# Optimization experiments

Measured on AMD Instinct MI355X. Metric: run time of the kernel, lower is better.

## Reference

```python
import math
import jax
import jax.numpy as jnp
from jax import lax

D_MODEL = 1024
BATCH = 4
SEQ = 8192
DEPTH = 4
DEC_BATCH = 16
DEC_SEQ = 32
PAST_LEN = 2048

CHUNK = 64
Q_BLOCK = 128
EPS = 1e-6
A_HEADS = 4
A_HEAD_DIM = 64
A_VDIM = 2 * A_HEAD_DIM
A_WIDTH = A_HEADS * A_VDIM
ROPE_DIM = A_HEAD_DIM // 4
ROPE_THETA = 500000.0
G_HEADS = 4
G_DK = 64
G_DV = 128
G_WIDTH = G_HEADS * G_DV
G_GATE_RANK = 16
G_GATE_TAU = 16.0
LRU_WIDTH = 512
LRU_BLOCKS = 8
LRU_BLOCK = LRU_WIDTH // LRU_BLOCKS
LRU_CONV = 4
LRU_C = 8.0
D_FF = 2816
FFN_CONV = 3
N_BRANCH = 3
PROJ_SPLITS = (2 * A_HEADS * A_HEAD_DIM, 2 * A_HEADS * A_HEAD_DIM, A_WIDTH, G_HEADS * G_DK, G_HEADS * G_DK, G_WIDTH, G_WIDTH, G_GATE_RANK, LRU_WIDTH, LRU_WIDTH)
PROJ_WIDTH = sum(PROJ_SPLITS)


def rmsnorm(x, g):
    xf = x.astype(jnp.float32)
    y = xf * lax.rsqrt(jnp.mean(xf * xf, axis=-1, keepdims=True) + EPS) * g.astype(jnp.float32)
    return y.astype(x.dtype)


def head_rmsnorm(o, g):
    return o * lax.rsqrt(jnp.mean(o * o, axis=-1, keepdims=True) + EPS) * g.astype(jnp.float32)


def split_cols(z, widths):
    outs = []
    start = 0
    for w in widths:
        outs.append(z[..., start:start + w])
        start += w
    return outs


def causal_dwconv(x, buf, w, b):
    width = w.shape[0]
    t = x.shape[1]
    xp = jnp.concatenate([buf.astype(x.dtype), x], axis=1)
    y = b
    for j in range(width):
        y = y + xp[:, j:j + t] * w[j]
    return y, xp[:, t:]


def rope(x, pos):
    half = ROPE_DIM // 2
    inv = ROPE_THETA ** (-jnp.arange(half, dtype=jnp.float32) / half)
    ang = pos[:, None] * inv[None, :]
    cos = jnp.cos(ang)[:, None, None, :]
    sin = jnp.sin(ang)[:, None, None, :]
    x1 = x[..., :half]
    x2 = x[..., half:ROPE_DIM]
    return jnp.concatenate([x1 * cos - x2 * sin, x2 * cos + x1 * sin, x[..., ROPE_DIM:]], axis=-1)


def diff_scores(q, k, v, mask, lam):
    s = jnp.einsum('bqhcd,bkhcd->bhcqk', q, k) * (A_HEAD_DIM ** -0.5)
    s = jnp.where(mask, s, -jnp.inf)
    p = jax.nn.softmax(s, axis=-1)
    p = p[:, :, 0] - lam * p[:, :, 1]
    return jnp.einsum('bhqk,bkhe->bqhe', p, v)


def diff_attention(q, k, v, q_pos, k_pos, lam):
    b, t, h, _, d = q.shape
    qc = q_pos // CHUNK
    kc = k_pos // CHUNK
    if t > Q_BLOCK and t % Q_BLOCK == 0:
        nb = t // Q_BLOCK
        qb = q.reshape(b, nb, Q_BLOCK, h, 2, d).swapaxes(0, 1)
        qcb = qc.reshape(nb, Q_BLOCK)

        def block(args):
            qi, qci = args
            return diff_scores(qi, k, v, kc[None, :] <= qci[:, None], lam)

        o = lax.map(block, (qb, qcb))
        return o.swapaxes(0, 1).reshape(b, t, h, v.shape[-1])
    return diff_scores(q, k, v, kc[None, :] <= qc[:, None], lam)


def gla_chunk(s0, q, k, v, la):
    L = q.shape[1]
    b_cum = jnp.cumsum(la, axis=1)
    inter = jnp.einsum('bthk,bhkv->bthv', q * jnp.exp(b_cum), s0)
    tri = jnp.tril(jnp.ones((L, L), dtype=bool))
    dif = b_cum[:, :, None] - b_cum[:, None, :]
    decay = jnp.exp(jnp.where(tri[None, :, :, None, None], dif, -jnp.inf))
    att = jnp.einsum('bthk,btshk,bshk->bhts', q, decay, k)
    intra = jnp.einsum('bhts,bshv->bthv', att, v)
    b_last = b_cum[:, -1]
    s_new = jnp.exp(b_last)[..., None] * s0 + jnp.einsum('bshk,bshv->bhkv', k * jnp.exp(b_last[:, None] - b_cum), v)
    return s_new, inter + intra


def gla(q, k, v, la, s0):
    b, t, h, _ = q.shape
    L = min(CHUNK, t)
    nc = t // L

    def to_blocks(a):
        return a.reshape(b, nc, L, h, a.shape[-1]).swapaxes(0, 1)

    def step(s, inp):
        qc, kc, vc, lc = inp
        return gla_chunk(s, qc, kc, vc, lc)

    s_fin, o = lax.scan(step, s0, (to_blocks(q), to_blocks(k), to_blocks(v), to_blocks(la)))
    return s_fin, o.swapaxes(0, 1).reshape(b, t, h, v.shape[-1])


def _lin_combine(e1, e2):
    a1, b1 = e1
    a2, b2 = e2
    return a1 * a2, a2 * b1 + b2


def rg_lru(xc, h0, wa, ba, wx, bx, lam):
    b, t, w = xc.shape
    xf = xc.astype(jnp.float32)
    xb = xf.reshape(b, t, LRU_BLOCKS, LRU_BLOCK)
    r = jax.nn.sigmoid(jnp.einsum('btni,nij->btnj', xb, wa.astype(jnp.float32)).reshape(b, t, w) + ba.astype(jnp.float32))
    i = jax.nn.sigmoid(jnp.einsum('btni,nij->btnj', xb, wx.astype(jnp.float32)).reshape(b, t, w) + bx.astype(jnp.float32))
    log_a = -LRU_C * r * jax.nn.softplus(-lam.astype(jnp.float32))
    a = jnp.exp(log_a)
    u = jnp.sqrt(-jnp.expm1(2.0 * log_a)) * (i * xf)
    a_cum, h_zero = lax.associative_scan(_lin_combine, (a, u), axis=1)
    h = a_cum * h0[:, None, :] + h_zero
    return h, h[:, -1]


def layer(x, l, k_past, v_past, s_gla, lru_buf, h_lru, ffn_buf, params):
    (norm_mix, w_in, lambda_qk, attn_subln, w_gla_gate2, b_gla_gate, gla_norm, lru_conv_w, lru_conv_b,
     lru_wa, lru_ba, lru_wx, lru_bx, lru_lambda, w_branch_attn, w_branch_gla, w_branch_lru, w_merge, b_merge,
     w_out, norm_ffn, w_ffn_gate, ffn_conv_w, ffn_conv_b, w_ffn_up, w_ffn_down) = params
    f32 = jnp.float32
    dt = x.dtype
    b, t, _ = x.shape
    p_len = k_past.shape[1]
    xn = rmsnorm(x, norm_mix)
    z = xn @ w_in
    aq, ak, av, gq, gk, gv, gr, ga, lx, lg = split_cols(z, PROJ_SPLITS)

    q_pos = p_len + jnp.arange(t, dtype=jnp.int32)
    k_pos = jnp.arange(p_len + t, dtype=jnp.int32)
    rp = q_pos.astype(f32)
    q = rope(aq.astype(f32).reshape(b, t, A_HEADS, 2, A_HEAD_DIM), rp)
    k = rope(ak.astype(f32).reshape(b, t, A_HEADS, 2, A_HEAD_DIM), rp)
    v = av.astype(f32).reshape(b, t, A_HEADS, A_VDIM)
    k_all = jnp.concatenate([k_past.astype(f32), k], axis=1)
    v_all = jnp.concatenate([v_past.astype(f32), v], axis=1)
    lam_init = 0.8 - 0.6 * math.exp(-0.3 * l)
    lq = lambda_qk.astype(f32)
    lam = jnp.exp(jnp.sum(lq[0] * lq[1])) - jnp.exp(jnp.sum(lq[2] * lq[3])) + lam_init
    o = diff_attention(q, k_all, v_all, q_pos, k_pos, lam)
    o = head_rmsnorm(o, attn_subln) * (1.0 - lam_init)
    y_attn = o.reshape(b, t, A_WIDTH).astype(dt) @ w_branch_attn

    gq_ = gq.astype(f32).reshape(b, t, G_HEADS, G_DK) * (G_DK ** -0.5)
    gk_ = gk.astype(f32).reshape(b, t, G_HEADS, G_DK)
    gv_ = gv.astype(f32).reshape(b, t, G_HEADS, G_DV)
    la = jax.nn.log_sigmoid((ga @ w_gla_gate2 + b_gla_gate).astype(f32)).reshape(b, t, G_HEADS, G_DK) / G_GATE_TAU
    s_new, go = gla(gq_, gk_, gv_, la, s_gla.astype(f32))
    go = head_rmsnorm(go, gla_norm) * jax.nn.silu(gr.astype(f32).reshape(b, t, G_HEADS, G_DV))
    y_gla = go.reshape(b, t, G_WIDTH).astype(dt) @ w_branch_gla

    xc, lru_buf_new = causal_dwconv(lx, lru_buf, lru_conv_w, lru_conv_b)
    h, h_last = rg_lru(xc, h_lru.astype(f32), lru_wa, lru_ba, lru_wx, lru_bx, lru_lambda)
    y_lru = (h * jax.nn.gelu(lg.astype(f32))).astype(dt) @ w_branch_lru

    g = jax.nn.sigmoid((xn @ w_merge + b_merge).astype(f32)).reshape(b, t, N_BRANCH, D_MODEL)
    merged = g[:, :, 0] * y_attn.astype(f32) + g[:, :, 1] * y_gla.astype(f32) + g[:, :, 2] * y_lru.astype(f32)
    x = x + merged.astype(dt) @ w_out

    hn = rmsnorm(x, norm_ffn)
    gu = hn @ w_ffn_gate
    gc, ffn_buf_new = causal_dwconv(gu, ffn_buf, ffn_conv_w, ffn_conv_b)
    f = jax.nn.gelu(gc.astype(f32)) * (hn @ w_ffn_up).astype(f32)
    x = x + f.astype(dt) @ w_ffn_down
    return x, (k.astype(dt), v.astype(dt), s_new.astype(dt), lru_buf_new, h_last.astype(dt), ffn_buf_new)


def trunk(x, cache_k, cache_v, st_gla, st_lru_conv, st_lru_h, st_ffn_conv, layer_params, norm_final):
    outs = [[], [], [], [], [], []]
    for l in range(DEPTH):
        p = tuple(w[l] for w in layer_params)
        x, new = layer(x, l, cache_k[l], cache_v[l], st_gla[l], st_lru_conv[l], st_lru_h[l], st_ffn_conv[l], p)
        for lst, a in zip(outs, new):
            lst.append(a)
    y = rmsnorm(x, norm_final)
    return y, [jnp.stack(lst) for lst in outs]


def setup_inputs(seed: int = 0) -> dict:
    key = jax.random.key(seed)
    ks = iter(list(jax.random.split(key, 64)))
    f32 = jnp.float32

    def nrm(shape, scale):
        return jax.random.normal(next(ks), shape, f32) * scale

    def gain(shape):
        return 1.0 + nrm(shape, 0.02)

    u = jax.random.uniform(next(ks), (DEPTH, LRU_WIDTH), f32, 0.9, 0.999)
    base = u ** (1.0 / LRU_C)
    lru_lambda = jnp.log(base) - jnp.log1p(-base)
    return {
        'x_prompt': nrm((BATCH, SEQ, D_MODEL), 1.0),
        'x_sample': nrm((DEC_BATCH, DEC_SEQ, D_MODEL), 1.0),
        'cache_attn_k': nrm((DEPTH, DEC_BATCH, PAST_LEN, A_HEADS, 2, A_HEAD_DIM), 1.0),
        'cache_attn_v': nrm((DEPTH, DEC_BATCH, PAST_LEN, A_HEADS, A_VDIM), 1.0),
        'state_gla': nrm((DEPTH, DEC_BATCH, G_HEADS, G_DK, G_DV), 1.0),
        'state_lru_conv': nrm((DEPTH, DEC_BATCH, LRU_CONV - 1, LRU_WIDTH), 1.0),
        'state_lru_h': nrm((DEPTH, DEC_BATCH, LRU_WIDTH), 0.5),
        'state_ffn_conv': nrm((DEPTH, DEC_BATCH, FFN_CONV - 1, D_FF), 1.0),
        'norm_mix': gain((DEPTH, D_MODEL)),
        'w_in': nrm((DEPTH, D_MODEL, PROJ_WIDTH), D_MODEL ** -0.5),
        'lambda_qk': nrm((DEPTH, 4, A_HEAD_DIM), 0.1),
        'attn_subln': gain((DEPTH, A_VDIM)),
        'w_gla_gate2': nrm((DEPTH, G_GATE_RANK, G_HEADS * G_DK), G_GATE_RANK ** -0.5),
        'b_gla_gate': nrm((DEPTH, G_HEADS * G_DK), 0.01),
        'gla_norm': gain((DEPTH, G_DV)),
        'lru_conv_w': nrm((DEPTH, LRU_CONV, LRU_WIDTH), 0.5),
# ... rest of the reference not shown
```

## Files before the change

kernel.hip:

```cpp
#include <hip/hip_runtime.h>
#include <hip/hip_cooperative_groups.h>
#include <cstdio>
namespace cg = cooperative_groups;

#define DI __device__ __forceinline__
typedef unsigned short u16;
using bf16x8 = __attribute__((ext_vector_type(8))) short;
using f32x4 = __attribute__((ext_vector_type(4))) float;
using u32x4 = __attribute__((ext_vector_type(4))) unsigned;
#define MFMA16(a, b, c) __builtin_amdgcn_mfma_f32_16x16x32_bf16((a), (b), (c), 0, 0, 0)

constexpr int DM = 1024, PB = 4, PT = 8192, SBT = 16, STT = 32, PAST = 2048, NL = 4;
constexpr int MP = PB * PT, MS = SBT * STT, MT = MP + MS;
constexpr int SKP = 2112;
constexpr int SKV = PAST + STT;
constexpr int DFF = 2816, PW = 4112, PWP = 4224;
constexpr int NGI = PB * 4 * 128 + SBT * 4;
constexpr int NLC = MP / 64 + SBT;
constexpr float EPS = 1e-6f;
constexpr int LDK = 1088;

constexpr size_t W_IN = 0, W_MG = W_IN + (size_t)4096 * LDK, W_BR = W_MG + (size_t)3072 * LDK, W_OUT = W_BR + (size_t)3 * 1024 * 512,
                 W_FG = W_OUT + (size_t)1024 * 3072, W_FU = W_FG + (size_t)DFF * LDK, W_FD = W_FU + (size_t)DFF * LDK,
                 W_WA = W_FD + (size_t)1024 * DFF, W_WX = W_WA + 32768, W_LAYER = W_WX + 32768;

struct Params {
  const float* in[35];
  float* out;
  char* ws;
};

constexpr size_t al(size_t x) { return (x + 255) & ~(size_t)255; }
constexpr size_t O_WT = 0;
constexpr size_t O_ROPE = al(O_WT + W_LAYER * NL * 2);
constexpr size_t O_LAM = al(O_ROPE + 2 * 8192 * 8 * 4);
constexpr size_t O_XN = al(O_LAM + 256);
constexpr size_t O_REG = al(O_XN + (size_t)MT * LDK * 2);
constexpr size_t O_QB = O_REG;
constexpr size_t O_KB = al(O_QB + (size_t)MT * 512 * 2);
constexpr size_t O_KS = al(O_KB + (size_t)MP * 512 * 2);
constexpr size_t O_VT = al(O_KS + (size_t)SBT * SKP * 512 * 2);
constexpr size_t O_VTS = al(O_VT + (size_t)MP * 512 * 2);
constexpr size_t O_GQ = al(O_VTS + (size_t)SBT * SKP * 512 * 2);
constexpr size_t O_GK = al(O_GQ + (size_t)MT * 256 * 2);
constexpr size_t O_GV = al(O_GK + (size_t)MT * 256 * 2);
constexpr size_t O_GR = al(O_GV + (size_t)MT * 512 * 2);
constexpr size_t O_GA = al(O_GR + (size_t)MT * 512 * 2);
constexpr size_t O_LX = al(O_GA + (size_t)MT * 16 * 4);
constexpr size_t O_LG = al(O_LX + (size_t)MT * 512 * 4);
constexpr size_t O_KVT = al(O_LG + (size_t)MT * 512 * 2);
constexpr size_t O_DEC = al(O_KVT + (size_t)NGI * 8192 * 2);
constexpr size_t O_HL = al(O_DEC + (size_t)NGI * 64 * 4);
constexpr size_t O_PP = al(O_HL + (size_t)MT * 512 * 2);
constexpr size_t O_CA = al(O_PP + (size_t)MT * 512 * 2);
constexpr size_t O_CH = al(O_CA + (size_t)NLC * 512 * 4);
constexpr size_t O_HS = al(O_CH + (size_t)NLC * 512 * 4);
constexpr size_t O_OA = al(O_HS + (size_t)NLC * 512 * 4);
constexpr size_t O_OG = al(O_OA + (size_t)MT * 512 * 2);
constexpr size_t O_OL = al(O_OG + (size_t)MT * 512 * 2);
constexpr size_t O_END1 = al(O_OL + (size_t)MT * 512 * 2);
constexpr size_t O_YP = O_QB;
static_assert(O_YP + (size_t)MT * 3072 * 2 <= O_OA, "Y buffer overlaps live mixer outputs");
constexpr size_t O_GU = O_REG;
constexpr size_t O_FF = al(O_GU + (size_t)MT * DFF * 2);
constexpr size_t O_END2 = al(O_FF + (size_t)MT * DFF * 2);
constexpr size_t WS_NEED = O_END1 > O_END2 ? O_END1 : O_END2;

constexpr size_t Y_P = 0, Y_S = Y_P + (size_t)MP * 1024, K_P = Y_S + (size_t)MS * 1024, V_P = K_P + (size_t)NL * MP * 512,
                 GLA_P = V_P + (size_t)NL * MP * 512, LC_P = GLA_P + (size_t)NL * PB * 32768, LH_P = LC_P + (size_t)NL * PB * 3 * 512,
                 FC_P = LH_P + (size_t)NL * PB * 512, K_S = FC_P + (size_t)NL * PB * 2 * DFF, V_S = K_S + (size_t)NL * MS * 512,
                 GLA_S = V_S + (size_t)NL * MS * 512, LC_S = GLA_S + (size_t)NL * SBT * 32768, LH_S = LC_S + (size_t)NL * SBT * 3 * 512,
                 FC_S = LH_S + (size_t)NL * SBT * 512, OUT_TOTAL = FC_S + (size_t)NL * SBT * 2 * DFF;

DI int TID() { int t = threadIdx.x & 255; asm volatile("" : "+v"(t)); return t; }
DI int TID512() { int t = threadIdx.x; asm volatile("" : "+v"(t)); return t; }
DI u16 f2bf(float x) { __bf16 h = (__bf16)x; return __builtin_bit_cast(u16, h); }
DI float bf2f(u16 h) { return __uint_as_float(((unsigned)h) << 16); }
typedef __bf16 bf16v2_t __attribute__((ext_vector_type(2)));
typedef float f32v2_t __attribute__((ext_vector_type(2)));
DI unsigned pack2(float a, float b) { f32v2_t v = {a, b}; bf16v2_t r = __builtin_convertvector(v, bf16v2_t); return __builtin_bit_cast(unsigned, r); }
DI float sigmoidf_(float x) { return __builtin_amdgcn_rcpf(1.f + __expf(-x)); }
DI float gelu_tanh(float x) { float u = 0.7978845608028654f * (x + 0.044715f * x * x * x); return x * sigmoidf_(2.f * u); }
DI float softplusf_(float x) { return fmaxf(x, 0.f) + __logf(1.f + __expf(-fabsf(x))); }
DI float wave_sum(float v) {
  for (int o = 32; o > 0; o >>= 1) v += __shfl_xor(v, o);
  return v;
}

DI void gemm512(const u16* __restrict__ A, int lda, const u16* __restrict__ B, int ldb, int K, f32x4 (&acc)[8][4], char* smem) {
  const int tid = TID512(), lane = tid & 63, wid = tid >> 6, wr = wid >> 2, wc = wid & 3, fr = lane & 15, fq = lane >> 4;
  const int lrow = tid >> 3;
  const int gch = (tid & 7) ^ ((lrow >> 1) & 7);
  const unsigned aov = (unsigned)(lrow * lda + gch * 8);
  const unsigned bov = (unsigned)(lrow * ldb + gch * 8);
  const int soff = tid * 16;
  const int sw = (fr >> 1) & 7;
  const int aoff = (wr * 128 + fr) * 128, boff = 32768 + (wc * 64 + fr) * 128;
  const int nk = K >> 6;
  asm volatile("s_waitcnt vmcnt(0) lgkmcnt(0)" ::: "memory");
  __builtin_amdgcn_s_barrier();
#pragma unroll
  for (int i = 0; i < 4; ++i) {
    __builtin_amdgcn_global_load_lds((const unsigned*)((A + (size_t)i * 64 * lda) + aov), (unsigned*)(smem + soff + i * 8192), 16, 0, 0);
    __builtin_amdgcn_global_load_lds((const unsigned*)((B + (size_t)i * 64 * ldb) + bov), (unsigned*)(smem + 32768 + soff + i * 8192), 16, 0, 0);
  }
  asm volatile("s_waitcnt vmcnt(0)" ::: "memory");
  __builtin_amdgcn_s_barrier();
  for (int kt = 0; kt < nk; ++kt) {
    const int buf = kt & 1;
    if (kt + 1 < nk) {
      char* st = smem + (buf ^ 1) * 65536 + soff;
      const u16* An = A + (kt + 1) * 64;
      const u16* Bn = B + (kt + 1) * 64;
#pragma unroll
      for (int i = 0; i < 4; ++i) {
        __builtin_amdgcn_global_load_lds((const unsigned*)((An + (size_t)i * 64 * lda) + aov), (unsigned*)(st + i * 8192), 16, 0, 0);
        __builtin_amdgcn_global_load_lds((const unsigned*)((Bn + (size_t)i * 64 * ldb) + bov), (unsigned*)(st + 32768 + i * 8192), 16, 0, 0);
      }
    }
    const char* Sb = smem + buf * 65536;
#pragma unroll
    for (int ks = 0; ks < 2; ++ks) {
      const int co = ((ks * 4 + fq) ^ sw) << 4;
      bf16x8 bfr[4];
#pragma unroll
      for (int n = 0; n < 4; ++n) bfr[n] = *(const bf16x8*)(Sb + boff + n * 2048 + co);
#pragma unroll
      for (int mh = 0; mh < 2; ++mh) {
        bf16x8 af[4];
#pragma unroll
        for (int m = 0; m < 4; ++m) af[m] = *(const bf16x8*)(Sb + aoff + (mh * 4 + m) * 2048 + co);
#pragma unroll
        for (int m = 0; m < 4; ++m)
#pragma unroll
          for (int n = 0; n < 4; ++n) acc[mh * 4 + m][n] = MFMA16(af[m], bfr[n], acc[mh * 4 + m][n]);
      }
    }
    asm volatile("s_waitcnt vmcnt(0) lgkmcnt(0)" ::: "memory");
    __builtin_amdgcn_s_barrier();
  }
}
DI void zero_acc8(f32x4 (&acc)[8][4]) {
#pragma unroll
  for (int m = 0; m < 8; ++m)
#pragma unroll
    for (int n = 0; n < 4; ++n) acc[m][n] = f32x4{0.f, 0.f, 0.f, 0.f};
}
#define EPI_IDS const int tid = TID512(), lane = tid & 63, wid = tid >> 6, wr = wid >> 2, wc = wid & 3, fr = lane & 15, fq = lane >> 4


constexpr int IMG_LD = 264;
constexpr int IMGF_LD = 260;
DI void img_barrier() { asm volatile("s_waitcnt vmcnt(0) lgkmcnt(0)" ::: "memory"); __builtin_amdgcn_s_barrier(); }
template <bool ROPE>
DI float epi_val(const f32x4 (&acc)[8][4], int m, int n, int j, const float* cs4, const float* sn4, int fr) {
  float v = acc[m][n][j];
  if (ROPE && n == 0) {
    const float pr = __shfl_xor(v, 8);
    v = (fr < 8) ? v * cs4[j] - pr * sn4[j] : v * cs4[j] + pr * sn4[j];
  }
  return v;
}
template <bool ROPE>
DI void img_put_bf16(const f32x4 (&acc)[8][4], char* smem, int rowoff, float scale, int prow0, const float* cosT) {
  EPI_IDS;
  u16* img = (u16*)smem + (wr * 128 + fq * 4 + rowoff) * IMG_LD + wc * 64 + fr;
#pragma unroll
  for (int m = 0; m < 8; ++m) {
    float cs4[4] = {0.f, 0.f, 0.f, 0.f}, sn4[4] = {0.f, 0.f, 0.f, 0.f};
    if (ROPE) {
#pragma unroll
      for (int j = 0; j < 4; ++j) { const int pos = prow0 + wr * 128 + m * 16 + fq * 4 + j; cs4[j] = cosT[pos * 8 + (fr & 7)]; sn4[j] = cosT[8192 * 8 + pos * 8 + (fr & 7)]; }
    }
#pragma unroll
    for (int n = 0; n < 4; ++n)
#pragma unroll
      for (int j = 0; j < 4; ++j) img[(m * 16 + j) * IMG_LD + n * 16] = f2bf(epi_val<ROPE>(acc, m, n, j, cs4, sn4, fr) * scale);
  }
}
DI void img_store_bf16(u16* dst, int ld, const char* smem, int rowoff) {
  const int tid = TID512();
#pragma unroll
  for (int q = 0; q < 16; ++q) {
    const int slot = tid + q * 512, row = slot >> 5, c16 = slot & 31;
    *(u32x4*)(dst + (size_t)row * ld + c16 * 8) = *(const u32x4*)(smem + (row + rowoff) * (IMG_LD * 2) + c16 * 16);
  }
}
DI void img_load_bf16(const u16* src, int ld, char* smem, int nrows, int rowoff) {
  for (int slot = TID512(); slot < nrows * 32; slot += 512) {
    const int row = slot >> 5, c16 = slot & 31;
    *(u32x4*)(smem + (row + rowoff) * (IMG_LD * 2) + c16 * 16) = *(const u32x4*)(src + (size_t)row * ld + c16 * 8);
  }
}
template <bool ROPE>
DI void imgf_put(const f32x4 (&acc)[8][4], int h, char* smem, int prow0, const float* cosT) {
  EPI_IDS;
  if (wr == h) {
    float* f = (float*)smem + (fq * 4) * IMGF_LD + wc * 64 + fr;
#pragma unroll
    for (int m = 0; m < 8; ++m) {
      float cs4[4] = {0.f, 0.f, 0.f, 0.f}, sn4[4] = {0.f, 0.f, 0.f, 0.f};
      if (ROPE) {
#pragma unroll
        for (int j = 0; j < 4; ++j) { const int pos = prow0 + wr * 128 + m * 16 + fq * 4 + j; cs4[j] = cosT[pos * 8 + (fr & 7)]; sn4[j] = cosT[8192 * 8 + pos * 8 + (fr & 7)]; }
      }
#pragma unroll
      for (int n = 0; n < 4; ++n)
#pragma unroll
        for (int j = 0; j < 4; ++j) f[(m * 16 + j) * IMGF_LD + n * 16] = epi_val<ROPE>(acc, m, n, j, cs4, sn4, fr);
    }
  }
}
template <bool ADD>
DI void imgf_store(float* dst, int ld, const char* smem) {
  const int tid = TID512();
  const unsigned o0 = (unsigned)((tid >> 6) * ld + (tid & 63) * 4);
  const char* src = smem + (tid >> 6) * (IMGF_LD * 4) + (tid & 63) * 16;
#pragma unroll
  for (int q = 0; q < 16; ++q) {
// ... 79 lines not shown
    }
    t -= 3 * 128;
    if (t < 768) { const int cp = t / 256, tt = t % 256; transpose_tile(p.in[27] + (size_t)l * 1024 * 1024, 1024, (tt % 16) * 64, (tt / 16) * 64, 64, W + W_OUT + cp * 1024, 3072, (tt / 16) * 64, tile); return; }
    t -= 768;
    if (t < 704) { transpose_tile(p.in[29] + (size_t)l * 1024 * DFF, DFF, (t % 16) * 64, (t / 16) * 64, 64, W + W_FG, LDK, (t / 16) * 64, tile); return; }
    t -= 704;
    if (t < 704) { transpose_tile(p.in[32] + (size_t)l * 1024 * DFF, DFF, (t % 16) * 64, (t / 16) * 64, 64, W + W_FU, LDK, (t / 16) * 64, tile); return; }
    t -= 704;
    if (t < 704) { transpose_tile(p.in[33] + (size_t)l * DFF * 1024, 1024, (t % 44) * 64, (t / 44) * 64, 64, W + W_FD, DFF, (t / 44) * 64, tile); return; }
    t -= 704;
    if (t < 8) { transpose_tile(p.in[17] + (size_t)l * 32768 + t * 4096, 64, 0, 0, 64, W + W_WA + t * 4096, 64, 0, tile); return; }
    t -= 8;
    transpose_tile(p.in[19] + (size_t)l * 32768 + t * 4096, 64, 0, 0, 64, W + W_WX + t * 4096, 64, 0, tile);
    return;
  }
  it -= PREP_T;
  if (it < PREP_COPY) {
    size_t base = (size_t)it * 4096;
    float* X = p.out;
#pragma unroll
    for (int i = 0; i < 4; ++i) {
      size_t e = base + (size_t)(tid + i * 256) * 4;
      float4 v = (e < (size_t)MP * 1024) ? *(const float4*)(p.in[0] + e) : *(const float4*)(p.in[1] + (e - (size_t)MP * 1024));
      *(float4*)(X + e) = v;
    }
    return;
  }
  it -= PREP_COPY;
  if (it < PREP_ROPE) {
    int e = it * 256 + tid, pos = e >> 3, i = e & 7;
    double inv = pow(500000.0, -(double)i / 8.0);
    double ang = (double)pos * inv;
    double kq = rint(ang * 0.15915494309189535);
    double r = ang - kq * 6.283185307179586;
    float rf = (float)r;
    float* cs = (float*)(p.ws + O_ROPE);
    cs[e] = cosf(rf);
    cs[8192 * 8 + e] = sinf(rf);
    return;
  }
  if (it == PREP_ROPE && tid < 64 * NL) {
    int l = tid >> 6, i = tid & 63;
    const float* lq = p.in[10] + (size_t)l * 256;
    float a = lq[i] * lq[64 + i], b = lq[128 + i] * lq[192 + i];
    a = wave_sum(a); b = wave_sum(b);
    if (i == 0) {
      float lam_init = 0.8f - 0.6f * __expf(-0.3f * (float)l);
      ((float*)(p.ws + O_LAM))[l] = __expf(a) - __expf(b) + lam_init;
    }
  }
}

DI bool xcd_tile(int B, int G, int iter, int MTILES, int NT, int& mt, int& nt) {
  const int nxb = G >> 3;
  const int x = B & 7, lb = B >> 3;
  const int q = MTILES >> 3, r = MTILES & 7;
  const int mx = q + (x < r ? 1 : 0);
  const int mbase = x * q + (x < r ? x : r);
  const int j = lb + iter * nxb;
  if (j >= mx * NT) return false;
  const int band = j / (8 * NT);
  const int rem = j - band * 8 * NT;
  const int nb = (mx - band * 8) < 8 ? (mx - band * 8) : 8;
  mt = mbase + band * 8 + rem % nb;
  nt = rem / nb;
  return true;
}

constexpr int PB_KC = SBT * PAST * 512 / 4096;
constexpr int PB_VC = SBT * 32 * 8;

DI void projin_tile(const Params& p, int l, int mt, int nt, char* smem) {
  const int row0 = mt * 256, col0 = nt * 256;
  const u16* W = (const u16*)(p.ws + O_WT) + (size_t)l * W_LAYER + W_IN;
  const u16* XN = (const u16*)(p.ws + O_XN);
  f32x4 acc[8][4];
  zero_acc8(acc);
  gemm512(XN + (size_t)row0 * LDK, LDK, W + (size_t)col0 * LDK, LDK, 1024, acc, smem);
  const float* cosT = (const float*)(p.ws + O_ROPE);
  const float* sinT = cosT + 8192 * 8;
  if (mt < 128) {
    const int prow0 = row0 & 8191;
    if (nt < 2) {
      tile_out_bf16<true>(acc, (u16*)(p.ws + O_QB) + (size_t)row0 * 512 + col0, 512, smem, 0.125f, prow0, cosT);
    } else if (nt < 4) {
      tile_out_f32<false, true>(acc, p.out + K_P + ((size_t)l * MP + row0) * 512 + (col0 - 512), 512, smem, prow0, cosT);
      tile_out_bf16<true>(acc, (u16*)(p.ws + O_KB) + (size_t)row0 * 512 + (col0 - 512), 512, smem, 1.f, prow0, cosT);
    } else if (nt < 6) {
      tile_out_f32<false, false>(acc, p.out + V_P + ((size_t)l * MP + row0) * 512 + (col0 - 1024), 512, smem, 0, nullptr);
      EPI_IDS;
      u16* VT = (u16*)(p.ws + O_VT);
      const unsigned vb = (unsigned)((row0 >> 13) * 512 + (col0 - 1024) + wc * 64 + fr) * (unsigned)PT + (unsigned)((row0 & 8191) + wr * 128 + fq * 4);
#pragma unroll
      for (int m = 0; m < 8; ++m) {
        asm volatile("" ::: "memory");
#pragma unroll
        for (int n = 0; n < 4; ++n) {
          const uint2 pk = {pack2(acc[m][n][0], acc[m][n][1]), pack2(acc[m][n][2], acc[m][n][3])};
          *(uint2*)(VT + (vb + (unsigned)(n * 16 * PT + m * 16))) = pk;
        }
      }
    } else if (nt >= 12 && nt < 14) {
      tile_out_f32<false, false>(acc, (float*)(p.ws + O_LX) + (size_t)row0 * 512 + (col0 - 3072), 512, smem, 0, nullptr);
    } else {
      u16* dst; int ld = 512, cbase;
      if (nt == 6) { dst = (u16*)(p.ws + O_GQ); ld = 256; cbase = 1536; }
      else if (nt == 7) { dst = (u16*)(p.ws + O_GK); ld = 256; cbase = 1792; }
      else if (nt < 10) { dst = (u16*)(p.ws + O_GV); cbase = 2048; }
      else if (nt < 12) { dst = (u16*)(p.ws + O_GR); cbase = 2560; }
      else { dst = (u16*)(p.ws + O_LG); cbase = 3584; }
      tile_out_bf16<false>(acc, dst + (size_t)row0 * ld + (col0 - cbase), ld, smem, nt == 6 ? 0.125f : 1.f, 0, nullptr);
    }
    return;
  }
  EPI_IDS;
  const bool isS = row0 >= MP;
  if (nt < 4) {
    const bool isq = nt < 2;
    u16* QB = (u16*)(p.ws + O_QB);
    u16* KB = (u16*)(p.ws + O_KB);
    u16* KS = (u16*)(p.ws + O_KS);
#pragma unroll
    for (int m = 0; m < 8; ++m) {
      asm volatile("" ::: "memory");
#pragma unroll
      for (int n = 0; n < 4; ++n)
#pragma unroll
        for (int j = 0; j < 4; ++j) {
          const int row = row0 + wr * 128 + m * 16 + fq * 4 + j;
          const int col = col0 + wc * 64 + n * 16 + fr;
          float v = acc[m][n][j];
          int b, t;
          if (isS) { int rs = row - MP; b = rs >> 5; t = rs & 31; } else { b = row >> 13; t = row & 8191; }
          const int pos = isS ? PAST + t : t;
          if (n == 0) {
            float pr = __shfl_xor(v, 8);
            float cs = cosT[pos * 8 + (fr & 7)], sn = sinT[pos * 8 + (fr & 7)];
            v = (fr < 8) ? v * cs - pr * sn : v * cs + pr * sn;
          }
          if (isq) {
            QB[(size_t)row * 512 + col] = f2bf(v * 0.125f);
          } else {
            const int ck = col - 512;
            if (isS) {
              p.out[K_S + ((size_t)l * MS + (row - MP)) * 512 + ck] = v;
              KS[((size_t)b * SKP + PAST + t) * 512 + ck] = f2bf(v);
            } else {
              p.out[K_P + ((size_t)l * MP + row) * 512 + ck] = v;
              KB[(size_t)row * 512 + ck] = f2bf(v);
            }
          }
        }
    }
  } else if (nt < 6) {
    u16* VT = (u16*)(p.ws + O_VT);
    u16* VTS = (u16*)(p.ws + O_VTS);
#pragma unroll
    for (int m = 0; m < 8; ++m) {
      asm volatile("" ::: "memory");
#pragma unroll
      for (int n = 0; n < 4; ++n) {
        const int rowb = row0 + wr * 128 + m * 16 + fq * 4;
        const int cv = col0 - 1024 + wc * 64 + n * 16 + fr;
        const int h = cv >> 7, vd = cv & 127;
        int b, t;
        if (isS) { int rs = rowb - MP; b = rs >> 5; t = rs & 31; } else { b = rowb >> 13; t = rowb & 8191; }
#pragma unroll
        for (int j = 0; j < 4; ++j) {
          if (isS) p.out[V_S + ((size_t)l * MS + (rowb + j - MP)) * 512 + cv] = acc[m][n][j];
          else p.out[V_P + ((size_t)l * MP + rowb + j) * 512 + cv] = acc[m][n][j];
        }
        uint2 pk = {pack2(acc[m][n][0], acc[m][n][1]), pack2(acc[m][n][2], acc[m][n][3])};
        if (isS) *(uint2*)(VTS + ((size_t)(b * 4 + h) * 128 + vd) * SKP + PAST + t) = pk;
        else *(uint2*)(VT + ((size_t)(b * 4 + h) * 128 + vd) * PT + t) = pk;
      }
    }
  } else {
    u16* dst16 = nullptr; float* dst32 = nullptr; int ld = 512, cbase = 0; float scale = 1.f;
    if (nt == 6) { dst16 = (u16*)(p.ws + O_GQ); ld = 256; cbase = 1536; scale = 0.125f; }
    else if (nt == 7) { dst16 = (u16*)(p.ws + O_GK); ld = 256; cbase = 1792; }
    else if (nt < 10) { dst16 = (u16*)(p.ws + O_GV); cbase = 2048; }
    else if (nt < 12) { dst16 = (u16*)(p.ws + O_GR); cbase = 2560; }
    else if (nt < 14) { dst32 = (float*)(p.ws + O_LX); cbase = 3072; }
    else { dst16 = (u16*)(p.ws + O_LG); cbase = 3584; }
#pragma unroll
    for (int m = 0; m < 8; ++m) {
      asm volatile("" ::: "memory");
#pragma unroll
      for (int n = 0; n < 4; ++n)
#pragma unroll
        for (int j = 0; j < 4; ++j) {
          const int row = row0 + wr * 128 + m * 16 + fq * 4 + j;
          const int c = col0 + wc * 64 + n * 16 + fr - cbase;
          const float v = acc[m][n][j] * scale;
          if (dst16) dst16[(size_t)row * ld + c] = f2bf(v);
          else dst32[(size_t)row * ld + c] = v;
        }
    }
  }
}

DI void cache_conv_item(const Params& p, int l, int it, char* smem) {
  const int tid = TID();
  if (it < PB_KC) {
    const float* src = p.in[2] + (size_t)l * SBT * PAST * 512;
    u16* KS = (u16*)(p.ws + O_KS);
#pragma unroll
    for (int i = 0; i < 4; ++i) {
      size_t e = (size_t)it * 4096 + (size_t)(tid + i * 256) * 4;
      float4 v = *(const float4*)(src + e);
      size_t b = e / ((size_t)PAST * 512), r = e % ((size_t)PAST * 512);
      *(uint2*)(KS + b * SKP * 512 + r) = uint2{pack2(v.x, v.y), pack2(v.z, v.w)};
    }
    return;
  }
  it -= PB_KC;
  const int b = it / 256, r = it % 256, ptile = r / 8, ctile = r % 8;
  const float* src = p.in[3] + ((size_t)l * SBT + b) * PAST * 512;
  u16* VTS = (u16*)(p.ws + O_VTS);
  transpose_tile(src, 512, ptile * 64, ctile * 64, 64, VTS + (size_t)b * 512 * SKP, SKP, ctile * 64, (float*)smem);
}

DI int kswz(int key) { return (((key >> 3) & 3) << 2) | (key & 3); }

DI void attn_item(const Params& p, int l, int idx, char* smem) {
  const int tid = TID512(), lane = tid & 63, wid = tid >> 6, fr = lane & 15, fq = lane >> 4;
  bool isS; int b, h, cp;
  if (idx < 1024) {
    isS = false;
    const int r = idx >> 8, pos = idx & 255, q = pos >> 4, base = 63 - 16 * r;
    cp = (r & 1) ? base - 15 + q : base - q;
    b = (pos & 15) >> 2; h = pos & 3;
  } else { isS = true; const int s = idx - 1024; b = s >> 2; h = s & 3; cp = 0; }
  const int nkt = isS ? 33 : 2 * cp + 2;
  const int klen = isS ? SKV : nkt * 64;
  const int mykt = isS ? 33 : (wid < 4 ? 2 * cp + 1 : 2 * cp + 2);
  const u16* QB = (const u16*)(p.ws + O_QB);
  const u16* Kg = isS ? (const u16*)(p.ws + O_KS) + (size_t)b * SKP * 512 + h * 128 : (const u16*)(p.ws + O_KB) + (size_t)b * PT * 512 + h * 128;
  const int vstride = isS ? SKP : PT;
  const u16* Vg = (isS ? (const u16*)(p.ws + O_VTS) : (const u16*)(p.ws + O_VT)) + (size_t)(b * 4 + h) * 128 * vstride;
  const int qrow0 = isS ? MP + b * 32 : b * PT + cp * 128;
  const bool wactive = isS ? (wid < 2) : true;
  const int qrow = qrow0 + wid * 16 + fr;
  bf16x8 qf[2][2];
#pragma unroll
  for (int mp = 0; mp < 2; ++mp)
#pragma unroll
    for (int ks = 0; ks < 2; ++ks)
      qf[mp][ks] = wactive ? *(const bf16x8*)(QB + (size_t)qrow * 512 + h * 128 + mp * 64 + ks * 32 + fq * 8) : bf16x8{0, 0, 0, 0, 0, 0, 0, 0};
  f32x4 ot[2][8];
#pragma unroll
  for (int mp = 0; mp < 2; ++mp)
#pragma unroll
    for (int n = 0; n < 8; ++n) ot[mp][n] = f32x4{0.f, 0.f, 0.f, 0.f};
  float mrun[2] = {-INFINITY, -INFINITY}, lrun[2] = {0.f, 0.f};
  char* Ks = smem;
  char* Vs = smem + 32768;
  const int kkey = tid >> 4, vvd = tid >> 3;
  const int kgch = (tid & 15) ^ kswz(kkey);
  const int vgch = (tid & 7) ^ ((vvd >> 1) & 7);
  const int soff = tid * 16;
  asm volatile("s_waitcnt vmcnt(0) lgkmcnt(0)" ::: "memory");
  __builtin_amdgcn_s_barrier();
#pragma unroll
  for (int i = 0; i < 2; ++i) {
    __builtin_amdgcn_global_load_lds((const unsigned*)(Kg + (size_t)(kkey + i * 32) * 512 + kgch * 8), (unsigned*)(Ks + soff + i * 8192), 16, 0, 0);
    __builtin_amdgcn_global_load_lds((const unsigned*)(Vg + (size_t)(vvd + i * 64) * vstride + vgch * 8), (unsigned*)(Vs + soff + i * 8192), 16, 0, 0);
  }
  asm volatile("s_waitcnt vmcnt(0)" ::: "memory");
  __builtin_amdgcn_s_barrier();
  for (int kt = 0; kt < nkt; ++kt) {
    const int buf = kt & 1;
    const bool more = kt + 1 < nkt;
    if (more) {
      const int nb = buf ^ 1;
#pragma unroll
      for (int i = 0; i < 2; ++i) {
        __builtin_amdgcn_global_load_lds((const unsigned*)(Kg + (size_t)((kt + 1) * 64 + kkey + i * 32) * 512 + kgch * 8), (unsigned*)(Ks + nb * 16384 + soff + i * 8192), 16, 0, 0);
        __builtin_amdgcn_global_load_lds((const unsigned*)(Vg + (size_t)(vvd + i * 64) * vstride + (kt + 1) * 64 + vgch * 8), (unsigned*)(Vs + nb * 16384 + soff + i * 8192), 16, 0, 0);
      }
    }
    const bool active = wactive && kt < mykt;
    if (active) {
      const char* Kb = Ks + buf * 16384;
      const char* Vb = Vs + buf * 16384;
      f32x4 st[2][4];
#pragma unroll
      for (int mp = 0; mp < 2; ++mp)
#pragma unroll
        for (int mt = 0; mt < 4; ++mt) {
          const int key = 32 * (mt >> 1) + 8 * (fr >> 2) + 4 * (mt & 1) + (fr & 3);
          f32x4 a = {0.f, 0.f, 0.f, 0.f};
#pragma unroll
          for (int ks = 0; ks < 2; ++ks) {
            bf16x8 kf = *(const bf16x8*)(Kb + key * 256 + (((mp * 8 + ks * 4 + fq) ^ kswz(key)) << 4));
            a = MFMA16(kf, qf[mp][ks], a);
          }
          st[mp][mt] = a;
        }
      const bool needmask = (kt + 1) * 64 > klen;
#pragma unroll
      for (int mp = 0; mp < 2; ++mp) {
        if (needmask) {
#pragma unroll
          for (int mt = 0; mt < 4; ++mt)
#pragma unroll
            for (int j = 0; j < 4; ++j) {
              const int key = kt * 64 + 32 * (mt >> 1) + 8 * fq + 4 * (mt & 1) + j;
              if (key >= klen) st[mp][mt][j] = -INFINITY;
            }
        }
        float mx = -INFINITY;
#pragma unroll
        for (int mt = 0; mt < 4; ++mt)
#pragma unroll
          for (int j = 0; j < 4; ++j) mx = fmaxf(mx, st[mp][mt][j]);
        mx = fmaxf(mx, __shfl_xor(mx, 16));
        mx = fmaxf(mx, __shfl_xor(mx, 32));
        const float mnew = fmaxf(mrun[mp], mx);
        const float alpha = __expf(mrun[mp] - mnew);
        mrun[mp] = mnew;
        float ps = 0.f;
#pragma unroll
        for (int mt = 0; mt < 4; ++mt)
#pragma unroll
          for (int j = 0; j < 4; ++j) { float e = __expf(st[mp][mt][j] - mnew); st[mp][mt][j] = e; ps += e; }
        lrun[mp] = lrun[mp] * alpha + ps;
#pragma unroll
        for (int n = 0; n < 8; ++n) { ot[mp][n][0] *= alpha; ot[mp][n][1] *= alpha; ot[mp][n][2] *= alpha; ot[mp][n][3] *= alpha; }
      }
      bf16x8 pf[2][2];
#pragma unroll
      for (int mp = 0; mp < 2; ++mp)
#pragma unroll
        for (int s = 0; s < 2; ++s) {
          uint4 u = {pack2(st[mp][2 * s][0], st[mp][2 * s][1]), pack2(st[mp][2 * s][2], st[mp][2 * s][3]),
                     pack2(st[mp][2 * s + 1][0], st[mp][2 * s + 1][1]), pack2(st[mp][2 * s + 1][2], st[mp][2 * s + 1][3])};
          pf[mp][s] = __builtin_bit_cast(bf16x8, u);
        }
#pragma unroll
      for (int n = 0; n < 8; ++n) {
        const int vd = n * 16 + fr;
#pragma unroll
        for (int s = 0; s < 2; ++s) {
          bf16x8 vf = *(const bf16x8*)(Vb + vd * 128 + (((s * 4 + fq) ^ ((vd >> 1) & 7)) << 4));
          ot[0][n] = MFMA16(vf, pf[0][s], ot[0][n]);
          ot[1][n] = MFMA16(vf, pf[1][s], ot[1][n]);
        }
      }
    }
    asm volatile("s_waitcnt vmcnt(0) lgkmcnt(0)" ::: "memory");
    __builtin_amdgcn_s_barrier();
  }
  if (wactive) {
    float l0 = lrun[0], l1 = lrun[1];
    l0 += __shfl_xor(l0, 16); l0 += __shfl_xor(l0, 32);
    l1 += __shfl_xor(l1, 16); l1 += __shfl_xor(l1, 32);
    const float lam = ((const float*)(p.ws + O_LAM))[l];
    const float lam_init = 0.8f - 0.6f * __expf(-0.3f * (float)l);
    const float i0 = 1.f / l0, i1 = lam / l1;
    float ss = 0.f;
#pragma unroll
    for (int n = 0; n < 8; ++n)
#pragma unroll
      for (int j = 0; j < 4; ++j) { float o = ot[0][n][j] * i0 - ot[1][n][j] * i1; ot[0][n][j] = o; ss += o * o; }
    ss += __shfl_xor(ss, 16); ss += __shfl_xor(ss, 32);
    const float rs = rsqrtf(ss * (1.f / 128.f) + EPS) * (1.f - lam_init);
    const float* g = p.in[11] + (size_t)l * 128;
    u16* OA = (u16*)(p.ws + O_OA) + (size_t)qrow * 512 + h * 128;
#pragma unroll
    for (int n = 0; n < 8; ++n) {
      const int vd = n * 16 + fq * 4;
      float4 gg = *(const float4*)(g + vd);
      *(uint2*)(OA + vd) = uint2{pack2(ot[0][n][0] * rs * gg.x, ot[0][n][1] * rs * gg.y), pack2(ot[0][n][2] * rs * gg.z, ot[0][n][3] * rs * gg.w)};
    }
  }
}

constexpr int LP = 72;
constexpr int BCS = 68;
DI void gla_decode(int gi, bool& isS, int& b, int& h, int& c, int& row0, int& Lc) {
  if (gi < PB * 4 * 128) { isS = false; c = gi & 127; h = (gi >> 7) & 3; b = gi >> 9; row0 = b * PT + c * 64; Lc = 64; }
  else { isS = true; int s = gi - PB * 4 * 128; b = s >> 2; h = s & 3; c = 0; row0 = MP + b * 32; Lc = 32; }
}
DI void gla_bcum(const Params& p, int l, int row0, int Lc, int h, float* bc, float* tot, float* gas) {
  const int tid = TID(), kd = tid & 63, tq = tid >> 6;
  const float* W2 = p.in[12] + (size_t)l * 16 * 256 + h * 64 + kd;
  const float b2 = p.in[13][(size_t)l * 256 + h * 64 + kd];
  const float* GA = (const float*)(p.ws + O_GA);
  {
    const int r = tid >> 2, part = tid & 3;
    float4 v = {0.f, 0.f, 0.f, 0.f};
    if (r < Lc) v = *(const float4*)(GA + (size_t)(row0 + r) * 16 + part * 4);
    *(float4*)(gas + r * 16 + part * 4) = v;
  }
  float w[16];
#pragma unroll
  for (int r = 0; r < 16; ++r) w[r] = W2[r * 256];
  __syncthreads();
  float run = 0.f;
#pragma unroll
  for (int i = 0; i < 16; ++i) {
    const int t = tq * 16 + i;
    const float4* ga = (const float4*)(gas + t * 16);
    const float4 g0 = ga[0], g1 = ga[1], g2 = ga[2], g3 = ga[3];
    const float x = b2 + g0.x * w[0] + g0.y * w[1] + g0.z * w[2] + g0.w * w[3] + g1.x * w[4] + g1.y * w[5] + g1.z * w[6] + g1.w * w[7] +
                    g2.x * w[8] + g2.y * w[9] + g2.z * w[10] + g2.w * w[11] + g3.x * w[12] + g3.y * w[13] + g3.z * w[14] + g3.w * w[15];
    const float la = (t < Lc) ? -softplusf_(-x) * (1.f / 16.f) : 0.f;
    run += la;
    bc[t * BCS + kd] = run;
  }
  tot[tq * 64 + kd] = run;
  __syncthreads();
  float off = 0.f;
  for (int g = 0; g < tq; ++g) off += tot[g * 64 + kd];
#pragma unroll
  for (int i = 0; i < 16; ++i) bc[(tq * 16 + i) * BCS + kd] += off;
  __syncthreads();
}
DI void gla_load_vt(const Params& p, int row0, int Lc, int h, u16* vt) {
  const int tid = TID(), s = tid & 63, cg4 = tid >> 6;
  const u16* GV = (const u16*)(p.ws + O_GV) + (size_t)(row0 + s) * 512 + h * 128;
  u32x4 v[4];
#pragma unroll
  for (int i = 0; i < 4; ++i) v[i] = (s < Lc) ? *(const u32x4*)(GV + (cg4 + 4 * i) * 8) : u32x4{0u, 0u, 0u, 0u};
#pragma unroll
  for (int i = 0; i < 4; ++i) {
    const int vd0 = (cg4 + 4 * i) * 8;
#pragma unroll
    for (int e = 0; e < 4; ++e) {
      vt[(vd0 + 2 * e) * LP + s] = (u16)(v[i][e] & 0xffffu);
      vt[(vd0 + 2 * e + 1) * LP + s] = (u16)(v[i][e] >> 16);
    }
  }
}

DI void gla1_item(const Params& p, int l, int gi, char* smem) {
  bool isS; int b, h, c, row0, Lc;
  gla_decode(gi, isS, b, h, c, row0, Lc);
  const int tid = TID(), lane = tid & 63, wid = tid >> 6, fr = lane & 15, fq = lane >> 4;
  float* bc = (float*)smem;
  float* tot = (float*)(smem + 17408);
  u16* kh = (u16*)(smem + 18432);
  u16* vt = (u16*)(smem + 18432 + 9216);
  __syncthreads();
  gla_bcum(p, l, row0, Lc, h, bc, tot, (float*)kh);
  {
    const int s = tid & 63, c2 = tid >> 6;
    const u16* GK = (const u16*)(p.ws + O_GK) + (size_t)(row0 + s) * 256 + h * 64;
    u32x4 kv[2];
#pragma unroll
    for (int i = 0; i < 2; ++i) kv[i] = (s < Lc) ? *(const u32x4*)(GK + (c2 + 4 * i) * 8) : u32x4{0u, 0u, 0u, 0u};
#pragma unroll
    for (int i = 0; i < 2; ++i) {
      const int kd0 = (c2 + 4 * i) * 8;
#pragma unroll
      for (int e = 0; e < 8; ++e) {
        const unsigned w = kv[i][e >> 1];
        const float kf = bf2f((u16)((e & 1) ? (w >> 16) : (w & 0xffffu)));
        const float bl = bc[63 * BCS + kd0 + e];
        kh[(kd0 + e) * LP + s] = f2bf(kf * __expf(bl - bc[s * BCS + kd0 + e]));
      }
    }
    if (tid < 64) ((float*)(p.ws + O_DEC))[(size_t)gi * 64 + tid] = __expf(bc[63 * BCS + tid]);
  }
  gla_load_vt(p, row0, Lc, h, vt);
  __syncthreads();
  u16* KVT = (u16*)(p.ws + O_KVT) + (size_t)gi * 8192;
#pragma unroll
  for (int mi = 0; mi < 2; ++mi)
#pragma unroll
    for (int n = 0; n < 4; ++n) {
      const int m = wid * 2 + mi;
      f32x4 a = lds_mm<2>(vt, LP, m * 16, kh, LP, n * 16, f32x4{0.f, 0.f, 0.f, 0.f});
#pragma unroll
      for (int j = 0; j < 4; ++j) KVT[(m * 16 + fq * 4 + j) * 64 + n * 16 + fr] = f2bf(a[j]);
    }
}

constexpr int G2_ITEMS = (PB * 4 + SBT * 4) * 32;
DI void gla2_item(const Params& p, int l, int it) {
  const int seq = it >> 5, e = (it & 31) * 256 + TID();
  const int vd = e >> 6, kd = e & 63;
  u16* KVT = (u16*)(p.ws + O_KVT);
  const float* DEC = (const float*)(p.ws + O_DEC);
  if (seq < PB * 4) {
    float S = 0.f;
    const int gi0 = seq * 128;
    for (int c0 = 0; c0 < 128; c0 += 16) {
      u16 kvv[16]; float dd[16];
#pragma unroll
      for (int c = 0; c < 16; ++c) { kvv[c] = KVT[(size_t)(gi0 + c0 + c) * 8192 + e]; dd[c] = DEC[(size_t)(gi0 + c0 + c) * 64 + kd]; }
#pragma unroll
      for (int c = 0; c < 16; ++c) { KVT[(size_t)(gi0 + c0 + c) * 8192 + e] = f2bf(S); S = dd[c] * S + bf2f(kvv[c]); }
    }
    p.out[GLA_P + ((size_t)l * PB * 4 + seq) * 8192 + kd * 128 + vd] = S;
  } else {
    const int s = seq - PB * 4, gi = PB * 4 * 128 + s;
    const float S0 = p.in[4][((size_t)l * SBT * 4 + s) * 8192 + kd * 128 + vd];
    u16* q = KVT + (size_t)gi * 8192 + e;
    const float kv = bf2f(*q);
    const float d = DEC[(size_t)gi * 64 + kd];
    *q = f2bf(S0);
    p.out[GLA_S + ((size_t)l * SBT * 4 + s) * 8192 + kd * 128 + vd] = d * S0 + kv;
  }
}

DI void gla3_item(const Params& p, int l, int gi, char* smem) {
  bool isS; int b, h, c, row0, Lc;
  gla_decode(gi, isS, b, h, c, row0, Lc);
  const int tid = TID(), lane = tid & 63, wid = tid >> 6, fr = lane & 15, fq = lane >> 4;
  float* bc = (float*)smem;
  u16* att = (u16*)smem;
  float* tot = (float*)(smem + 17408);
  u16* qt = (u16*)(smem + 18432);
  u16* kt_ = (u16*)(smem + 18432 + 9216);
  u16* vt = (u16*)(smem + 18432 + 2 * 9216);
  u16* st = (u16*)(smem + 18432 + 2 * 9216 + 18432);
  __syncthreads();
  gla_bcum(p, l, row0, Lc, h, bc, tot, (float*)qt);
  const u16* KVT = (const u16*)(p.ws + O_KVT) + (size_t)gi * 8192;
  {
    const int s = tid & 63, c2 = tid >> 6;
    const u16* GQ = (const u16*)(p.ws + O_GQ) + (size_t)(row0 + s) * 256 + h * 64;
    const u16* GK = (const u16*)(p.ws + O_GK) + (size_t)(row0 + s) * 256 + h * 64;
    u32x4 qv[2], kv[2], sv[4];
#pragma unroll
    for (int i = 0; i < 2; ++i) {
      qv[i] = (s < Lc) ? *(const u32x4*)(GQ + (c2 + 4 * i) * 8) : u32x4{0u, 0u, 0u, 0u};
      kv[i] = (s < Lc) ? *(const u32x4*)(GK + (c2 + 4 * i) * 8) : u32x4{0u, 0u, 0u, 0u};
    }
#pragma unroll
    for (int i = 0; i < 4; ++i) { const int id = tid + i * 256; sv[i] = *(const u32x4*)(KVT + (id >> 3) * 64 + (id & 7) * 8); }
#pragma unroll
    for (int i = 0; i < 2; ++i) {
      const int kd0 = (c2 + 4 * i) * 8;
      u32x4 qo, ko;
#pragma unroll
      for (int e2 = 0; e2 < 4; ++e2) {
        const float b0 = bc[s * BCS + kd0 + 2 * e2], b1 = bc[s * BCS + kd0 + 2 * e2 + 1];
        const float e0 = __expf(b0), e1 = __expf(b1);
        const float q0 = bf2f((u16)(qv[i][e2] & 0xffffu)) * e0, q1 = bf2f((u16)(qv[i][e2] >> 16)) * e1;
        const float k0 = bf2f((u16)(kv[i][e2] & 0xffffu)) / e0, k1 = bf2f((u16)(kv[i][e2] >> 16)) / e1;
        qo[e2] = pack2(q0, q1);
        ko[e2] = pack2(k0, k1);
      }
      *(u32x4*)(qt + s * LP + kd0) = qo;
      *(u32x4*)(kt_ + s * LP + kd0) = ko;
    }
#pragma unroll
    for (int i = 0; i < 4; ++i) { const int id = tid + i * 256; *(u32x4*)(st + (id >> 3) * LP + (id & 7) * 8) = sv[i]; }
  }
  gla_load_vt(p, row0, Lc, h, vt);
  __syncthreads();
  {
    f32x4 a[4];
#pragma unroll
    for (int n = 0; n < 4; ++n) a[n] = lds_mm<2>(qt, LP, wid * 16, kt_, LP, n * 16, f32x4{0.f, 0.f, 0.f, 0.f});
#pragma unroll
    for (int n = 0; n < 4; ++n)
#pragma unroll
      for (int j = 0; j < 4; ++j) {
        const int t = wid * 16 + fq * 4 + j, s = n * 16 + fr;
        att[t * LP + s] = f2bf(t >= s ? a[n][j] : 0.f);
      }
  }
  __syncthreads();
  f32x4 o[8];
#pragma unroll
  for (int n = 0; n < 8; ++n) {
    f32x4 a = lds_mm<2>(att, LP, wid * 16, vt, LP, n * 16, f32x4{0.f, 0.f, 0.f, 0.f});
    o[n] = lds_mm<2>(qt, LP, wid * 16, st, LP, n * 16, a);
  }
  const float* gn = p.in[14] + (size_t)l * 128;
  const u16* GR = (const u16*)(p.ws + O_GR);
  u16* OG = (u16*)(p.ws + O_OG);
  float gnv[8];
// ... 492 lines not shown
```

Baseline: 14.54 ms.

## Batch LDS loads before MFMAs, use exp2 softmax with lazy rescale

Gathers several independent tweaks. The GEMM inner loop now loads all eight A fragments before issuing its MFMAs, with sched_barriers around them. The attention kernel batches its K and V fragment loads ahead of the MFMAs, and the softmax is switched to exp2 by folding log2(e) into the query scale. It also skips the output rescale when no lane's running max grows and replaces the shuffle reductions with permlane swaps, and the GLA scan reads 32 steps per batch instead of 16. Together these aim to expose more LDS/VMEM latency hiding and cut transcendental and shuffle work, at the cost of more live registers, which could hurt occupancy.

```diff
diff --git a/kernel.hip b/kernel.hip
--- a/kernel.hip
+++ b/kernel.hip
@@ -18,6 +18,7 @@
 constexpr int NGI = PB * 4 * 128 + SBT * 4;
 constexpr int NLC = MP / 64 + SBT;
 constexpr float EPS = 1e-6f;
+constexpr float QSCALE = 0.125f * 1.4426950408889634f;
 constexpr int LDK = 1088;
 
 constexpr size_t W_IN = 0, W_MG = W_IN + (size_t)4096 * LDK, W_BR = W_MG + (size_t)3072 * LDK, W_OUT = W_BR + (size_t)3 * 1024 * 512,
@@ -82,6 +83,12 @@
 DI float sigmoidf_(float x) { return __builtin_amdgcn_rcpf(1.f + __expf(-x)); }
 DI float gelu_tanh(float x) { float u = 0.7978845608028654f * (x + 0.044715f * x * x * x); return x * sigmoidf_(2.f * u); }
 DI float softplusf_(float x) { return fmaxf(x, 0.f) + __logf(1.f + __expf(-fabsf(x))); }
+DI float quad_max(float v) {
+  auto a = __builtin_amdgcn_permlane16_swap(__float_as_uint(v), __float_as_uint(v), false, false);
+  v = fmaxf(__uint_as_float(a[0]), __uint_as_float(a[1]));
+  auto b = __builtin_amdgcn_permlane32_swap(__float_as_uint(v), __float_as_uint(v), false, false);
+  return fmaxf(__uint_as_float(b[0]), __uint_as_float(b[1]));
+}
 DI float wave_sum(float v) {
   for (int o = 32; o > 0; o >>= 1) v += __shfl_xor(v, o);
   return v;
@@ -122,19 +129,17 @@
 #pragma unroll
     for (int ks = 0; ks < 2; ++ks) {
       const int co = ((ks * 4 + fq) ^ sw) << 4;
-      bf16x8 bfr[4];
+      bf16x8 bfr[4], af[8];
 #pragma unroll
       for (int n = 0; n < 4; ++n) bfr[n] = *(const bf16x8*)(Sb + boff + n * 2048 + co);
 #pragma unroll
-      for (int mh = 0; mh < 2; ++mh) {
-        bf16x8 af[4];
-#pragma unroll
-        for (int m = 0; m < 4; ++m) af[m] = *(const bf16x8*)(Sb + aoff + (mh * 4 + m) * 2048 + co);
-#pragma unroll
-        for (int m = 0; m < 4; ++m)
-#pragma unroll
-          for (int n = 0; n < 4; ++n) acc[mh * 4 + m][n] = MFMA16(af[m], bfr[n], acc[mh * 4 + m][n]);
-      }
+      for (int m = 0; m < 8; ++m) af[m] = *(const bf16x8*)(Sb + aoff + m * 2048 + co);
+      __builtin_amdgcn_sched_barrier(0);
+#pragma unroll
+      for (int m = 0; m < 8; ++m)
+#pragma unroll
+        for (int n = 0; n < 4; ++n) acc[m][n] = MFMA16(af[m], bfr[n], acc[m][n]);
+      __builtin_amdgcn_sched_barrier(0);
     }
     asm volatile("s_waitcnt vmcnt(0) lgkmcnt(0)" ::: "memory");
     __builtin_amdgcn_s_barrier();
@@ -380,7 +385,7 @@
   if (mt < 128) {
     const int prow0 = row0 & 8191;
     if (nt < 2) {
-      tile_out_bf16<true>(acc, (u16*)(p.ws + O_QB) + (size_t)row0 * 512 + col0, 512, smem, 0.125f, prow0, cosT);
+      tile_out_bf16<true>(acc, (u16*)(p.ws + O_QB) + (size_t)row0 * 512 + col0, 512, smem, QSCALE, prow0, cosT);
     } else if (nt < 4) {
       tile_out_f32<false, true>(acc, p.out + K_P + ((size_t)l * MP + row0) * 512 + (col0 - 512), 512, smem, prow0, cosT);
       tile_out_bf16<true>(acc, (u16*)(p.ws + O_KB) + (size_t)row0 * 512 + (col0 - 512), 512, smem, 1.f, prow0, cosT);
@@ -437,7 +442,7 @@
             v = (fr < 8) ? v * cs - pr * sn : v * cs + pr * sn;
           }
           if (isq) {
-            QB[(size_t)row * 512 + col] = f2bf(v * 0.125f);
+            QB[(size_t)row * 512 + col] = f2bf(v * QSCALE);
           } else {
             const int ck = col - 512;
             if (isS) {
@@ -566,6 +571,7 @@
     __builtin_amdgcn_global_load_lds((const unsigned*)(Vg + (size_t)(vvd + i * 64) * vstride + vgch * 8), (unsigned*)(Vs + soff + i * 8192), 16, 0, 0);
   }
   asm volatile("s_waitcnt vmcnt(0)" ::: "memory");
+  asm volatile("" ::"v"(qf[0][0]), "v"(qf[0][1]), "v"(qf[1][0]), "v"(qf[1][1]));
   __builtin_amdgcn_s_barrier();
   for (int kt = 0; kt < nkt; ++kt) {
     const int buf = kt & 1;
@@ -583,19 +589,24 @@
       const char* Kb = Ks + buf * 16384;
       const char* Vb = Vs + buf * 16384;
       f32x4 st[2][4];
-#pragma unroll
-      for (int mp = 0; mp < 2; ++mp)
-#pragma unroll
-        for (int mt = 0; mt < 4; ++mt) {
-          const int key = 32 * (mt >> 1) + 8 * (fr >> 2) + 4 * (mt & 1) + (fr & 3);
-          f32x4 a = {0.f, 0.f, 0.f, 0.f};
-#pragma unroll
-          for (int ks = 0; ks < 2; ++ks) {
-            bf16x8 kf = *(const bf16x8*)(Kb + key * 256 + (((mp * 8 + ks * 4 + fq) ^ kswz(key)) << 4));
-            a = MFMA16(kf, qf[mp][ks], a);
+      {
+        bf16x8 kf[2][4][2];
+#pragma unroll
+        for (int mp = 0; mp < 2; ++mp)
+#pragma unroll
+          for (int mt = 0; mt < 4; ++mt) {
+            const int key = 32 * (mt >> 1) + 8 * (fr >> 2) + 4 * (mt & 1) + (fr & 3);
+#pragma unroll
+            for (int ks = 0; ks < 2; ++ks) kf[mp][mt][ks] = *(const bf16x8*)(Kb + key * 256 + (((mp * 8 + ks * 4 + fq) ^ kswz(key)) << 4));
           }
-          st[mp][mt] = a;
-        }
+#pragma unroll
+        for (int mp = 0; mp < 2; ++mp)
+#pragma unroll
+          for (int mt = 0; mt < 4; ++mt) {
+            f32x4 a = MFMA16(kf[mp][mt][0], qf[mp][0], (f32x4{0.f, 0.f, 0.f, 0.f}));
+            st[mp][mt] = MFMA16(kf[mp][mt][1], qf[mp][1], a);
+          }
+      }
       const bool needmask = (kt + 1) * 64 > klen;
 #pragma unroll
       for (int mp = 0; mp < 2; ++mp) {
@@ -613,19 +624,22 @@
         for (int mt = 0; mt < 4; ++mt)
 #pragma unroll
           for (int j = 0; j < 4; ++j) mx = fmaxf(mx, st[mp][mt][j]);
-        mx = fmaxf(mx, __shfl_xor(mx, 16));
-        mx = fmaxf(mx, __shfl_xor(mx, 32));
-        const float mnew = fmaxf(mrun[mp], mx);
-        const float alpha = __expf(mrun[mp] - mnew);
+        mx = quad_max(mx);
+        const float mold = mrun[mp];
+        const float mnew = fmaxf(mold, mx);
         mrun[mp] = mnew;
         float ps = 0.f;
 #pragma unroll
         for (int mt = 0; mt < 4; ++mt)
 #pragma unroll
-          for (int j = 0; j < 4; ++j) { float e = __expf(st[mp][mt][j] - mnew); st[mp][mt][j] = e; ps += e; }
-        lrun[mp] = lrun[mp] * alpha + ps;
-#pragma unroll
-        for (int n = 0; n < 8; ++n) { ot[mp][n][0] *= alpha; ot[mp][n][1] *= alpha; ot[mp][n][2] *= alpha; ot[mp][n][3] *= alpha; }
+          for (int j = 0; j < 4; ++j) { float e = __builtin_amdgcn_exp2f(st[mp][mt][j] - mnew); st[mp][mt][j] = e; ps += e; }
+        if (__any(mnew > mold)) {
+          const float alpha = __builtin_amdgcn_exp2f(mold - mnew);
+          lrun[mp] *= alpha;
+#pragma unroll
+          for (int n = 0; n < 8; ++n) { ot[mp][n][0] *= alpha; ot[mp][n][1] *= alpha; ot[mp][n][2] *= alpha; ot[mp][n][3] *= alpha; }
+        }
+        lrun[mp] += ps;
       }
       bf16x8 pf[2][2];
 #pragma unroll
@@ -637,14 +651,21 @@
           pf[mp][s] = __builtin_bit_cast(bf16x8, u);
         }
 #pragma unroll
-      for (int n = 0; n < 8; ++n) {
-        const int vd = n * 16 + fr;
-#pragma unroll
-        for (int s = 0; s < 2; ++s) {
-          bf16x8 vf = *(const bf16x8*)(Vb + vd * 128 + (((s * 4 + fq) ^ ((vd >> 1) & 7)) << 4));
-          ot[0][n] = MFMA16(vf, pf[0][s], ot[0][n]);
-          ot[1][n] = MFMA16(vf, pf[1][s], ot[1][n]);
+      for (int nh = 0; nh < 2; ++nh) {
+        bf16x8 vf[4][2];
+#pragma unroll
+        for (int n = 0; n < 4; ++n) {
+          const int vd = (nh * 4 + n) * 16 + fr;
+#pragma unroll
+          for (int s = 0; s < 2; ++s) vf[n][s] = *(const bf16x8*)(Vb + vd * 128 + (((s * 4 + fq) ^ ((vd >> 1) & 7)) << 4));
         }
+#pragma unroll
+        for (int n = 0; n < 4; ++n)
+#pragma unroll
+          for (int s = 0; s < 2; ++s) {
+            ot[0][nh * 4 + n] = MFMA16(vf[n][s], pf[0][s], ot[0][nh * 4 + n]);
+            ot[1][nh * 4 + n] = MFMA16(vf[n][s], pf[1][s], ot[1][nh * 4 + n]);
+          }
       }
     }
     asm volatile("s_waitcnt vmcnt(0) lgkmcnt(0)" ::: "memory");
@@ -785,12 +806,12 @@
   if (seq < PB * 4) {
     float S = 0.f;
     const int gi0 = seq * 128;
-    for (int c0 = 0; c0 < 128; c0 += 16) {
-      u16 kvv[16]; float dd[16];
-#pragma unroll
-      for (int c = 0; c < 16; ++c) { kvv[c] = KVT[(size_t)(gi0 + c0 + c) * 8192 + e]; dd[c] = DEC[(size_t)(gi0 + c0 + c) * 64 + kd]; }
-#pragma unroll
-      for (int c = 0; c < 16; ++c) { KVT[(size_t)(gi0 + c0 + c) * 8192 + e] = f2bf(S); S = dd[c] * S + bf2f(kvv[c]); }
+    for (int c0 = 0; c0 < 128; c0 += 32) {
+      u16 kvv[32]; float dd[32];
+#pragma unroll
+      for (int c = 0; c < 32; ++c) { kvv[c] = KVT[(size_t)(gi0 + c0 + c) * 8192 + e]; dd[c] = DEC[(size_t)(gi0 + c0 + c) * 64 + kd]; }
+#pragma unroll
+      for (int c = 0; c < 32; ++c) { KVT[(size_t)(gi0 + c0 + c) * 8192 + e] = f2bf(S); S = dd[c] * S + bf2f(kvv[c]); }
     }
     p.out[GLA_P + ((size_t)l * PB * 4 + seq) * 8192 + kd * 128 + vd] = S;
   } else {
```

Result: faster. 13.70 ms (-5.8%).
